# Performance work log

Hardware: AMD Instinct MI355X
Metric: run time of the kernel (lower is better)

Reference implementation:

```python
"""Two layers of a bidirectional hybrid encoder trunk with conditioning.

Each layer applies three sub-layers, each pre-normalised with RMSNorm and
adaLN-modulated (shift, scale, gate) by a per-sequence condition c:
  1. half-step SwiGLU FFN (macaron, residual weight 1/2)
  2. parallel head-group token mixing: ONE combined input projection whose
     columns are split between a Fourier group (FNet: real part of the 2-D DFT
     over positions x channels of each 128-channel group, then a per-group
     linear map) and a dilated sliding-window attention group (LongNet mixture
     of (window, dilation) = (128,1),(512,4),(2048,16), centred, rotary q/k,
     branches merged by softmax-denominator weights). Each group's output is
     RMS-normalised with its own gain, the groups are concatenated and sent
     through ONE output projection.
  3. half-step SwiGLU FFN (macaron, residual weight 1/2)
A final RMSNorm with gain is applied after the last layer.

Inputs:  x (BATCH, SEQ, D_MODEL) float32, c (BATCH, D_MODEL) float32, weights.
Output:  (BATCH, SEQ, D_MODEL).
"""
import jax, jax.numpy as jnp
from jax import lax

D_MODEL = 2048
BATCH = 4
SEQ = 4096
DEPTH = 2

D_MIX = D_MODEL
D_FOURIER = D_MIX // 2
D_ATTN = D_MIX - D_FOURIER
HEAD_DIM = 128
N_FOURIER_GROUPS = D_FOURIER // HEAD_DIM
N_HEADS = D_ATTN // HEAD_DIM
DILATED_PATTERNS = ((128, 1), (512, 4), (2048, 16))
ROPE_THETA = 10000.0
D_FF = 5632
N_MOD = 9
EPS = 1e-6
MASK_VALUE = -1e30


def rms_norm(x, gain=None):
    xf = x.astype(jnp.float32)
    y = xf * lax.rsqrt(jnp.mean(xf * xf, axis=-1, keepdims=True) + EPS)
    if gain is not None:
        y = y * gain.astype(jnp.float32)
    return y.astype(x.dtype)


def modulate(h, shift, scale):
    return h * (1.0 + scale[:, None, :]) + shift[:, None, :]


def swiglu(h, w_gu, w_down):
    g, u = jnp.split(h @ w_gu, 2, axis=-1)
    return (jax.nn.silu(g) * u) @ w_down


def rope(t, positions):
    half = HEAD_DIM // 2
    inv_freq = ROPE_THETA ** (-jnp.arange(half, dtype=jnp.float32) / half)
    ang = positions.astype(jnp.float32)[:, None] * inv_freq[None, :]
    cos = jnp.cos(ang)[None, :, None, :]
    sin = jnp.sin(ang)[None, :, None, :]
    t1, t2 = t[..., :half], t[..., half:]
    return jnp.concatenate([t1 * cos - t2 * sin, t2 * cos + t1 * sin], axis=-1)


def dilated_branch(q, k, v, window, dilation):
    """Centred dilated window attention: query p attends to p + j*dilation,
    |j| <= (window/2)/dilation. Keys are gathered by stride (positions with
    equal residue mod dilation form a subsequence), then a banded block
    sweep is done on each subsequence. Returns normalised output (B,S,H,Dh)
    and log softmax denominator (B,S,H)."""
    B, S, H, Dh = q.shape
    L = S // dilation
    reach = (window // 2) // dilation
    blk = reach
    nb = -(-L // blk)
    Lp = nb * blk

    def to_sub(a):
        return a.reshape(B, L, dilation, H, Dh).transpose(0, 2, 3, 1, 4)

    qs = jnp.pad(to_sub(q), ((0, 0), (0, 0), (0, 0), (0, Lp - L), (0, 0)))
    qs = qs.reshape(B, dilation, H, nb, blk, Dh)

    def key_bands(a):
        ap = jnp.pad(to_sub(a), ((0, 0), (0, 0), (0, 0), (blk, Lp - L + blk), (0, 0)))
        ap = ap.reshape(B, dilation, H, nb + 2, blk, Dh)
        return jnp.concatenate([ap[:, :, :, :-2], ap[:, :, :, 1:-1], ap[:, :, :, 2:]], axis=4)

    kb = key_bands(k)
    vb = key_bands(v)
    t_q = jnp.arange(nb)[:, None, None] * blk + jnp.arange(blk)[None, :, None]
    t_k = (jnp.arange(nb)[:, None, None] - 1) * blk + jnp.arange(3 * blk)[None, None, :]
    valid = (jnp.abs(t_q - t_k) <= reach) & (t_k >= 0) & (t_k < L)

    s = jnp.einsum('brhnid,brhnjd->brhnij', qs, kb) * (Dh ** -0.5)
    s = jnp.where(valid, s, MASK_VALUE)
    m = jnp.max(s, axis=-1, keepdims=True)
    p = jnp.exp(s - m)
    l = jnp.sum(p, axis=-1, keepdims=True)
    o = jnp.einsum('brhnij,brhnjd->brhnid', p, vb) / l
    lse = (m + jnp.log(l))[..., 0]
    o = o.reshape(B, dilation, H, Lp, Dh)[:, :, :, :L].transpose(0, 3, 1, 2, 4).reshape(B, S, H, Dh)
    lse = lse.reshape(B, dilation, H, Lp)[:, :, :, :L].transpose(0, 3, 1, 2).reshape(B, S, H)
    return o, lse


def hybrid_mixer(h, w_in, w_fourier, g_fourier_out, g_attn_out, w_out):
    B, S, _ = h.shape
    proj = h @ w_in
    u, q, k, v = jnp.split(proj, [D_FOURIER, D_FOURIER + D_ATTN, D_FOURIER + 2 * D_ATTN], axis=-1)

    u = u.reshape(B, S, N_FOURIER_GROUPS, HEAD_DIM).astype(jnp.float32)
    f = jnp.fft.fft2(u, axes=(1, 3), norm="ortho").real
    y_f = jnp.einsum('bsgc,gce->bsge', f, w_fourier.astype(jnp.float32)).reshape(B, S, D_FOURIER)

    pos = jnp.arange(S)
    q = rope(q.reshape(B, S, N_HEADS, HEAD_DIM).astype(jnp.float32), pos)
    k = rope(k.reshape(B, S, N_HEADS, HEAD_DIM).astype(jnp.float32), pos)
    v = v.reshape(B, S, N_HEADS, HEAD_DIM).astype(jnp.float32)
    branches = [dilated_branch(q, k, v, w, d) for (w, d) in DILATED_PATTERNS]
    outs = jnp.stack([b[0] for b in branches], axis=0)
    lses = jnp.stack([b[1] for b in branches], axis=0)
    wts = jax.nn.softmax(lses, axis=0)
    y_a = jnp.einsum('pbsh,pbshd->bshd', wts, outs).reshape(B, S, D_ATTN)

    y = jnp.concatenate([rms_norm(y_f, g_fourier_out), rms_norm(y_a, g_attn_out)], axis=-1)
    return y.astype(h.dtype) @ w_out


def setup_inputs(seed: int = 0) -> dict:
    key = jax.random.key(seed)
    ks = jax.random.split(key, 16)
    f32 = jnp.float32
    n = lambda k, shape, s: jax.random.normal(k, shape, f32) * s
    return {
        "x": n(ks[0], (BATCH, SEQ, D_MODEL), 1.0),
        "c": n(ks[1], (BATCH, D_MODEL), 1.0),
        "w_ada": n(ks[2], (DEPTH, D_MODEL, N_MOD * D_MODEL), D_MODEL ** -0.5),
        "b_ada": n(ks[3], (DEPTH, N_MOD * D_MODEL), 0.01),
        "w_ffn1_gu": n(ks[4], (DEPTH, D_MODEL, 2 * D_FF), D_MODEL ** -0.5),
        "w_ffn1_down": n(ks[5], (DEPTH, D_FF, D_MODEL), D_FF ** -0.5),
        "w_mix_in": n(ks[6], (DEPTH, D_MODEL, D_FOURIER + 3 * D_ATTN), D_MODEL ** -0.5),
        "w_fourier": n(ks[7], (DEPTH, N_FOURIER_GROUPS, HEAD_DIM, HEAD_DIM), HEAD_DIM ** -0.5),
        "g_fourier_out": 1.0 + n(ks[8], (DEPTH, D_FOURIER), 0.02),
        "g_attn_out": 1.0 + n(ks[9], (DEPTH, D_ATTN), 0.02),
        "w_mix_out": n(ks[10], (DEPTH, D_MIX, D_MODEL), D_MIX ** -0.5),
        "w_ffn2_gu": n(ks[11], (DEPTH, D_MODEL, 2 * D_FF), D_MODEL ** -0.5),
        "w_ffn2_down": n(ks[12], (DEPTH, D_FF, D_MODEL), D_FF ** -0.5),
        "g_final": 1.0 + n(ks[13], (D_MODEL,), 0.02),
    }


def reference(x, c, w_ada, b_ada, w_ffn1_gu, w_ffn1_down, w_mix_in, w_fourier,
              g_fourier_out, g_attn_out, w_mix_out, w_ffn2_gu, w_ffn2_down, g_final):
    c_act = jax.nn.silu(c)
    for l in range(DEPTH):
        mod = c_act @ w_ada[l] + b_ada[l]
        sh1, sc1, g1, sh2, sc2, g2, sh3, sc3, g3 = jnp.split(mod, N_MOD, axis=-1)
        h = modulate(rms_norm(x), sh1, sc1)
        x = x + 0.5 * g1[:, None, :] * swiglu(h, w_ffn1_gu[l], w_ffn1_down[l])
        h = modulate(rms_norm(x), sh2, sc2)
        x = x + g2[:, None, :] * hybrid_mixer(h, w_mix_in[l], w_fourier[l], g_fourier_out[l],
                                               g_attn_out[l], w_mix_out[l])
        h = modulate(rms_norm(x), sh3, sc3)
        x = x + 0.5 * g3[:, None, :] * swiglu(h, w_ffn2_gu[l], w_ffn2_down[l])
    return rms_norm(x, g_final)
```

## Files before the change

kernel.hip:

```cpp
#include <hip/hip_runtime.h>
#include <cstdio>
#include <cstdint>
namespace pg8 {
#define PG8_LAS __attribute__((address_space(3)))
typedef unsigned short bf16_t;
typedef short bf16x8 __attribute__((ext_vector_type(8)));
typedef float f32x4 __attribute__((ext_vector_type(4)));
typedef unsigned u32x4 __attribute__((ext_vector_type(4)));
constexpr int BM = 256, BK = 64, HALF = 128, HTB = HALF * BK * 2  , STAGE_BYTES = 8 * HTB, NXCD = 8, WGM = 8;

__host__ __device__ __forceinline__ int lds_byte(int r, int c) { const int st = (r >> 4) * 2 + (c >> 5), rr = r & 15, cc = c & 31, ob = rr * 64 + cc * 2; return st * 1024 + (ob ^ (((ob >> 9) & 1) << 5)); }
__host__ __device__ __forceinline__ void stage_rc(int b, int& R, int& C) { const int st = b / 1024, sb = b % 1024, swz = sb ^ (((sb >> 9) & 1) << 5); R = (st >> 1) * 16 + swz / 64; C = (st & 1) * 32 + (swz % 64) / 2; }
__host__ __device__ __forceinline__ int perm32(int rho) { const int n = rho >> 4, i = rho & 15; return 8 * (i >> 2) + 4 * n + (i & 3); }

struct Unit { int pm, pn; };
struct Gemm { const bf16_t* A; const bf16_t* Bt; int M, N, K; };

struct StaticOrder {
    int nM, nN, nwg, G, c;
    __host__ __device__ void init(int M, int N, int G_, int c_) { nM = M / BM; nN = N / BM; nwg = nM * nN; G = G_; c = c_; }
    __host__ __device__ bool next(int i, Unit& u) const {
        const long L = (long)i * G + c; if (L >= nwg) return false;
        int wgid = (int)L; { const int q = nwg / NXCD, r = nwg % NXCD, xcd = wgid % NXCD, off = wgid / NXCD; wgid = (xcd < r ? xcd * (q + 1) : r * (q + 1) + (xcd - r) * q) + off; }
        const int nig = WGM * nN, gid = wgid / nig, fm = gid * WGM, gsz = (nM - fm) < WGM ? (nM - fm) : WGM;
// ... 138 lines not shown
#undef PG8_WAIT_L
#undef PG8_BAR
#undef PG8_SCHED
}
}
constexpr int NWAVES = 8;
constexpr int BATCH = 4, SEQ = 4096, DM = 2048, FF = 5632, M = BATCH * SEQ, NH = 8, HD = 128, DF = 1024, DA = 1024, NMOD = 9, MODW = NMOD * DM;
constexpr float EPS = 1e-6f;
constexpr float QSCALE = 0.08838834764831845f * 1.4426950408889634f;

constexpr size_t MiB = 1u << 20;
constexpr size_t WS_CTL = 0, CTL_ZERO_BYTES = 1 * MiB;
constexpr size_t WS_MOD = 1 * MiB;
constexpr size_t WS_ROPE = 2 * MiB;
constexpr size_t WS_LSE = 6 * MiB;
constexpr size_t WS_YN = 7 * MiB + 768 * 1024;
constexpr size_t WS_NYQ = 7 * MiB + 512 * 1024;
constexpr size_t WS_PQ = 24 * MiB;
constexpr size_t WS_DMAT = 8 * MiB;
constexpr size_t WS_W = 72 * MiB;
constexpr size_t W_GU1 = 0, W_GU2 = 44 * MiB, W_D1 = 88 * MiB, W_D2 = 110 * MiB, W_F = 132 * MiB, W_QKV = 140 * MiB, W_OF = 152 * MiB, W_LAYER = 160 * MiB;
constexpr size_t WS_X = 392 * MiB;
constexpr size_t WS_H = 520 * MiB;
constexpr size_t WS_ACT = 584 * MiB;
constexpr size_t WS_UT = 760 * MiB;
constexpr size_t WS_HE = 792 * MiB;
constexpr size_t WS_HO = 1080 * MiB;
constexpr size_t WS_Q = 824 * MiB, WS_K = 856 * MiB, WS_V = 888 * MiB;
constexpr size_t WS_YF = 920 * MiB;
constexpr size_t WS_OP = 984 * MiB;
constexpr size_t WS_END = 1112 * MiB;
constexpr int CW_BAR = 4096;

constexpr int RING_BYTES = 131072;
constexpr int LDSCTL_OFF = RING_BYTES, MISC_OFF = LDSCTL_OFF + 320;
constexpr int LDS_BYTES = 147456;

#define GAS __attribute__((address_space(1)))
#define LAS __attribute__((address_space(3)))
typedef unsigned short bf16;
typedef unsigned v4u __attribute__((ext_vector_type(4)));
typedef unsigned v2u __attribute__((ext_vector_type(2)));
typedef float f32x4 __attribute__((ext_vector_type(4)));
typedef float f32x16 __attribute__((ext_vector_type(16)));
typedef short bf16x8 __attribute__((ext_vector_type(8)));
typedef short s16x4 __attribute__((ext_vector_type(4)));
typedef float f32x2_t __attribute__((ext_vector_type(2)));
typedef __bf16 bf16x2_t __attribute__((ext_vector_type(2)));
typedef GAS unsigned gu32;
#define LDS_WAIT() asm volatile("s_waitcnt lgkmcnt(0)" ::: "memory")
#define VM_WAIT() asm volatile("s_waitcnt vmcnt(0)" ::: "memory")
__device__ __forceinline__ unsigned pk2(float lo, float hi) { f32x2_t v = {lo, hi}; bf16x2_t b = __builtin_convertvector(v, bf16x2_t); return __builtin_bit_cast(unsigned, b); }
__device__ __forceinline__ v4u pk8(f32x4 a, f32x4 b) { v4u w; w.x = pk2(a[0], a[1]); w.y = pk2(a[2], a[3]); w.z = pk2(b[0], b[1]); w.w = pk2(b[2], b[3]); return w; }
__device__ __forceinline__ float bflo(unsigned u) { return __builtin_bit_cast(float, u << 16); }
__device__ __forceinline__ float bfhi(unsigned u) { return __builtin_bit_cast(float, u & 0xffff0000u); }
__device__ __forceinline__ float shfl_xor_f(float v, int o) {
    int l; asm volatile("v_mbcnt_lo_u32_b32 %0, -1, 0\n\tv_mbcnt_hi_u32_b32 %0, -1, %0" : "=v"(l));
    return __builtin_bit_cast(float, __builtin_amdgcn_ds_bpermute((l ^ o) << 2, __builtin_bit_cast(int, v)));
}
__device__ __forceinline__ float wave_sum(float v) {
#pragma unroll
    for (int o = 1; o < 64; o <<= 1) v += shfl_xor_f(v, o);
    return v;
}
#define XB_TMO      128
#define XB_XCNT(j)  (256  + 64 * (j))
#define XB_XSUB(j)  (1280 + 64 * (j))
#define XB_XGEN(j)  (2304 + 64 * (j))
#define XB_TOP      3328
#define XB_TOPGEN   3392
#define XCD_BAR_WORDS 3456
#define XB_SPIN_CAP (1u << 18)

__device__ __forceinline__ unsigned xb_ld(unsigned* p)              { return __hip_atomic_load(p, __ATOMIC_RELAXED, __HIP_MEMORY_SCOPE_AGENT); }
__device__ __forceinline__ unsigned xb_add(unsigned* p, unsigned v) { return __hip_atomic_fetch_add(p, v, __ATOMIC_RELAXED, __HIP_MEMORY_SCOPE_AGENT); }
__device__ __forceinline__ unsigned xb_xcc_id() { return (unsigned)__builtin_amdgcn_s_getreg((3 << 11) | 20) & 0xFu; }
#define XB_SPIN(cond, bar) do { unsigned _sp = 0; while (cond) { __builtin_amdgcn_s_sleep(1); \
    if ((++_sp & 255u) == 0u) { if (xb_ld(&(bar)[XB_TMO])) break; if (_sp > XB_SPIN_CAP) { atomicAdd(&(bar)[XB_TMO], 1u); break; } } } } while (0)

struct XcdBarrier {
    unsigned* bar; unsigned x;
    volatile LAS unsigned* st;
    int wv;
};
__device__ __forceinline__ int xb_lane() { int l; asm volatile("v_mbcnt_lo_u32_b32 %0, -1, 0\n\tv_mbcnt_hi_u32_b32 %0, -1, %0" : "=v"(l)); return l; }

__device__ __forceinline__ XcdBarrier xcd_barrier_post(unsigned* bar, volatile LAS unsigned* st) {
    XcdBarrier b; b.bar = bar; b.x = xb_xcc_id(); b.st = st; b.wv = 0;
    if (threadIdx.x == 0) (void)xb_add(&bar[XB_XCNT(b.x)], 1u);
    return b;
}
__device__ __forceinline__ void xcd_barrier_complete(unsigned* bar, unsigned x, unsigned& nloc, unsigned& nx) {
    const unsigned G = gridDim.x * gridDim.y * gridDim.z;
    unsigned sum, cnt, mine, sp = 0u;
    for (;;) {
        sum = 0u; cnt = 0u; mine = 0u;
#pragma unroll
        for (unsigned j = 0; j < 16; ++j) { const unsigned c = xb_ld(&bar[XB_XCNT(j)]); sum += c; cnt += (c > 0u) ? 1u : 0u; mine = (j == x) ? c : mine; }
        if (sum == G) break;
        __builtin_amdgcn_s_sleep(1);
        if ((++sp & 255u) == 0u) { if (xb_ld(&bar[XB_TMO])) break; if (sp > XB_SPIN_CAP) { atomicAdd(&bar[XB_TMO], 1u); break; } }
    }
    nloc = mine > 0u ? mine : 1u; nx = cnt > 0u ? cnt : 1u;
}

__device__ __forceinline__ void xcd_barrier(const XcdBarrier& b) {
// ... 91 lines not shown
#undef ER_PIN
#undef ER_PROC
        } else {
#pragma unroll
        for (int ai = 0; ai < 2; ++ai) {
            v4u xr[4][2][2];
#pragma unroll
            for (int m = 0; m < 4; ++m)
#pragma unroll
                for (int bj = 0; bj < 2; ++bj) { const int row = row0 + ai * 128 + m * 16; const unsigned offi = (unsigned)(row * DM + col0 + bj * 128);
                    xr[m][bj][0] = *(const v4u*)((const float*)xin + offi); xr[m][bj][1] = *(const v4u*)((const float*)xin + offi + 4); }
            asm volatile("s_waitcnt vmcnt(0)" ::: "memory");
#pragma unroll
            for (int m = 0; m < 4; ++m) {
                const int row = row0 + ai * 128 + m * 16;
#pragma unroll
                for (int bj = 0; bj < 2; ++bj) { const unsigned off = (unsigned)(row * DM + col0 + bj * 128);
                    const f32x4 x0 = __builtin_bit_cast(f32x4, xr[m][bj][0]), x1 = __builtin_bit_cast(f32x4, xr[m][bj][1]);
                    *(v4u*)(xout + off) = pk8(x0 + gv[bj][0] * acc[ai][bj][m][0], x1 + gv[bj][1] * acc[ai][bj][m][1]); }
            }
            asm volatile("" ::: "memory");
        }
        }
    }
};
struct EpiUT {
    static constexpr bool PERM = true, AFTER_DRAIN = false, MIDK = false;
    bf16* UT;
    __device__ __forceinline__ void operator()(const accv (&acc)[2][2][4][2], const pg8::Unit& u, int wr, int wc, int fr, int fq) const {
        const int r0 = u.pm * 256 + wr * 64 + fr, c0 = u.pn * 256 + wc * 32 + 8 * fq;
#pragma unroll
        for (int ai = 0; ai < 2; ++ai)
#pragma unroll
            for (int m = 0; m < 4; ++m) { const int ch = r0 + ai * 128 + m * 16;
#pragma unroll
                for (int bj = 0; bj < 2; ++bj) { const int tok = c0 + bj * 128, b = tok >> 11, par = (tok >> 10) & 1, jp = tok & 1023;
                    *(v4u*)(UT + (unsigned)(par * (4096 * 1024) + (b * 1024 + ch) * 1024 + jp)) = pk8(acc[ai][bj][m][0], acc[ai][bj][m][1]); } }
    }
};
struct EpiQKV {
    static constexpr bool PERM = true, AFTER_DRAIN = false, MIDK = false;
    bf16 *Q, *K, *V; const float *rc, *rs;
    __device__ __forceinline__ void operator()(const accv (&acc)[2][2][4][2], const pg8::Unit& u, int wr, int wc, int fr, int fq) const {
        const int sect = u.pn >> 2, t = u.pn & 3, row0 = u.pm * 256 + wr * 64 + fr, j0 = wc * 32 + 8 * fq;
        if (sect == 2) {
#pragma unroll
            for (int ai = 0; ai < 2; ++ai)
#pragma unroll
                for (int m = 0; m < 4; ++m) { const int row = row0 + ai * 128 + m * 16;
#pragma unroll
                    for (int bj = 0; bj < 2; ++bj) *(v4u*)(V + (unsigned)(row * 1024 + t * 256 + bj * 128 + j0)) = pk8(acc[ai][bj][m][0], acc[ai][bj][m][1]); }
        } else {
            const int head = 2 * t + (j0 >> 6), d0 = j0 & 63; bf16* dst = sect ? K : Q; const float sc = sect ? 1.f : QSCALE;
            f32x4 tb[8][4];
#define EQ_LOAD(g_) do { const int pos_ = (row0 + ((g_) >> 2) * 128 + ((g_) & 3) * 16) & 4095; \
                _Pragma("unroll") for (int n = 0; n < 2; ++n) { \
                    asm volatile("global_load_dwordx4 %0, %1, off" : "=v"(tb[g_][n]) : "v"(rc + (unsigned)(pos_ * 64 + d0 + 4 * n)) : "memory"); \
                    asm volatile("global_load_dwordx4 %0, %1, off" : "=v"(tb[g_][2 + n]) : "v"(rs + (unsigned)(pos_ * 64 + d0 + 4 * n)) : "memory"); } } while (0)
#define EQ_PROC(g_) do { asm volatile("" : "+v"(tb[g_][0]), "+v"(tb[g_][1]), "+v"(tb[g_][2]), "+v"(tb[g_][3])); \
                const int ai = (g_) >> 2, m = (g_) & 3, row = row0 + ai * 128 + m * 16; f32x4 o1[2], o2[2]; \
                _Pragma("unroll") for (int n = 0; n < 2; ++n) { const f32x4 cv = tb[g_][n], sv = tb[g_][2 + n], x1 = acc[ai][0][m][n], x2 = acc[ai][1][m][n]; \
                    o1[n] = (x1 * cv - x2 * sv) * sc; o2[n] = (x2 * cv + x1 * sv) * sc; } \
                bf16* p = dst + (unsigned)(row * 1024 + head * 128 + d0); \
                *(v4u*)p = pk8(o1[0], o1[1]); *(v4u*)(p + 64) = pk8(o2[0], o2[1]); } while (0)
            EQ_LOAD(0); EQ_LOAD(1);
            asm volatile("s_waitcnt vmcnt(4)" ::: "memory"); EQ_PROC(0); EQ_LOAD(2);
            asm volatile("s_waitcnt vmcnt(6)" ::: "memory"); EQ_PROC(1); EQ_LOAD(3);
            asm volatile("s_waitcnt vmcnt(6)" ::: "memory"); EQ_PROC(2); EQ_LOAD(4);
            asm volatile("s_waitcnt vmcnt(6)" ::: "memory"); EQ_PROC(3); EQ_LOAD(5);
            asm volatile("s_waitcnt vmcnt(6)" ::: "memory"); EQ_PROC(4); EQ_LOAD(6);
            asm volatile("s_waitcnt vmcnt(6)" ::: "memory"); EQ_PROC(5); EQ_LOAD(7);
            asm volatile("s_waitcnt vmcnt(6)" ::: "memory"); EQ_PROC(6);
            asm volatile("s_waitcnt vmcnt(2)" ::: "memory"); EQ_PROC(7);
            asm volatile("" ::: "memory");
#undef EQ_LOAD
#undef EQ_PROC
        }
    }
};
struct EpiPQ {
    static constexpr bool PERM = true, AFTER_DRAIN = false, MIDK = false;
    float* O;
    __device__ __forceinline__ void operator()(const accv (&acc)[2][2][4][2], const pg8::Unit& u, int wr, int wc, int fr, int fq) const {
        const int row0 = u.pm * 256 + wr * 64 + fr, col0 = u.pn * 256 + wc * 32 + 8 * fq;
#pragma unroll
        for (int ai = 0; ai < 2; ++ai)
#pragma unroll
            for (int m = 0; m < 4; ++m)
#pragma unroll
                for (int bj = 0; bj < 2; ++bj) { float* p = O + (unsigned)((row0 + ai * 128 + m * 16) * 4096 + col0 + bj * 128); *(f32x4*)p = acc[ai][bj][m][0]; *(f32x4*)(p + 4) = acc[ai][bj][m][1]; }
    }
};

template <int XF32> __device__ __forceinline__ void ld_row8(const void* rowp, int lane, int j, f32x4& a, f32x4& b) {
    if (XF32) { const f32x4* p = (const f32x4*)rowp + 2 * (lane + 64 * j); a = p[0]; b = p[1]; }
    else { const v4u xv = ((const v4u*)rowp)[lane + 64 * j]; a = (f32x4){bflo(xv[0]), bfhi(xv[0]), bflo(xv[1]), bfhi(xv[1])}; b = (f32x4){bflo(xv[2]), bfhi(xv[2]), bflo(xv[3]), bfhi(xv[3])}; }
}
__device__ __forceinline__ float ssq8(const f32x4& a, const f32x4& b) { return ((a[0] * a[0] + a[1] * a[1]) + (a[2] * a[2] + a[3] * a[3])) + ((b[0] * b[0] + b[1] * b[1]) + (b[2] * b[2] + b[3] * b[3])); }
__device__ __forceinline__ void p0_mod(LAS unsigned char* lds, const float* c, const float* w_ada, const float* b_ada, float* mod, int tid, int wave, int lane, int G) {
    LAS float* sl = (LAS float*)lds;
    LAS float* red = (LAS float*)(lds + 32768);
    for (int i = tid; i < 4 * DM; i += NWAVES * 64) { const float v = c[i]; sl[i] = v / (1.f + expf(-v)); }
    __syncthreads();
    for (int w = blockIdx.x; w < 256; w += G) {
        const int cg0 = 144 * w, l = cg0 / MODW, n0 = cg0 % MODW;
        if (lane < 36) {
            const float* Wp = w_ada + (size_t)l * DM * MODW + (size_t)(wave * 256) * MODW + n0 + 4 * lane;
            f32x4 a0 = {0.f, 0.f, 0.f, 0.f}, a1 = a0, a2 = a0, a3 = a0;
#pragma unroll 8
            for (int k = 0; k < 256; ++k) { const f32x4 wv = *(const f32x4*)(Wp + (size_t)k * MODW); const int kk = wave * 256 + k;
                a0 += wv * sl[kk]; a1 += wv * sl[DM + kk]; a2 += wv * sl[2 * DM + kk]; a3 += wv * sl[3 * DM + kk]; }
            LAS float* r = red + (wave * 36 + lane) * 16;
            *(LAS f32x4*)(r) = a0; *(LAS f32x4*)(r + 4) = a1; *(LAS f32x4*)(r + 8) = a2; *(LAS f32x4*)(r + 12) = a3;
        }
        __syncthreads();
        if (tid < 144) { const int ls = tid >> 2, cp = tid & 3;
#pragma unroll
            for (int b = 0; b < 4; ++b) { float s = b_ada[(size_t)l * MODW + n0 + tid];
#pragma unroll
                for (int v = 0; v < 8; ++v) s += red[(v * 36 + ls) * 16 + b * 4 + cp];
                mod[((size_t)l * 4 + b) * MODW + n0 + tid] = s; } }
        __syncthreads();
    }
}
__device__ __forceinline__ void p0_fold(LAS unsigned char* lds, const float* w_mix_in, const float* w_fourier, unsigned char* wsW, int tid, int G) {
    LAS float* tab = (LAS float*)lds;
    LAS float* Mx = (LAS float*)(lds + 512);
    LAS float* Wb = (LAS float*)(lds + 512 + 65536);
    const int lane = tid & 63, wv = tid >> 6, r32 = lane & 31, hi = lane >> 5;
    if (tid < 128) tab[tid] = cospif((float)tid * (1.f / 64.f)) * 0.08838834764831845f;
    __syncthreads();
    for (int w = blockIdx.x; w < 256; w += G) {
        const int combo = w >> 3, l = combo >> 4, g = (combo >> 1) & 7, part = combo & 1;
        const float* Wf = w_fourier + ((size_t)(l * 8 + g) * 128) * 128;
        { f32x16 acc[2];
#pragma unroll
          for (int tt = 0; tt < 2; ++tt)
#pragma unroll
              for (int i = 0; i < 16; ++i) acc[tt][i] = 0.f;
          for (int half = 0; half < 2; ++half) {
#pragma unroll
              for (int q = 0; q < 4; ++q) { const int i = tid + 512 * q, kk = i >> 5, c4 = i & 31;
                  *(LAS f32x4*)(Wb + kk * 128 + 4 * c4) = *(const f32x4*)(Wf + (size_t)(64 * half + kk) * 128 + 4 * c4); }
// ... 117 lines not shown
}
__device__ __forceinline__ void norm_mod_fold_phase(const bf16* x, const float* modl, int ch_shift, int ch_scale, bf16* H, bf16* HE, bf16* HO, int gw, int NGW, int lane) {
    for (int blk = gw; blk < BATCH * 512; blk += NGW) {
        const int b = blk >> 9, t0 = (blk & 511) * 4;
        const f32x4* shp = (const f32x4*)(modl + (size_t)b * MODW + ch_shift * DM); const f32x4* scp = (const f32x4*)(modl + (size_t)b * MODW + ch_scale * DM);
        f32x4 sh[4][2], sc[4][2];
#pragma unroll
        for (int j = 0; j < 4; ++j)
#pragma unroll
            for (int q = 0; q < 2; ++q) { sh[j][q] = shp[2 * (lane + 64 * j) + q]; sc[j][q] = scp[2 * (lane + 64 * j) + q] + 1.f; }
        for (int tt = 0; tt < 4; ++tt) {
            const int t = t0 + tt, ra = t, rb = t ? SEQ - t : SEQ / 2;
            const bf16* xa = x + (size_t)(b * SEQ + ra) * DM; const bf16* xb = x + (size_t)(b * SEQ + rb) * DM;
            f32x4 va[4][2], vb[4][2]; float sa = 0.f, sb = 0.f;
#pragma unroll
            for (int j = 0; j < 4; ++j) { ld_row8<0>(xa, lane, j, va[j][0], va[j][1]); ld_row8<0>(xb, lane, j, vb[j][0], vb[j][1]); }
#pragma unroll
            for (int j = 0; j < 4; ++j) { sa += ssq8(va[j][0], va[j][1]); sb += ssq8(vb[j][0], vb[j][1]); }
            const float ra_ = 1.f / sqrtf(wave_sum(sa) * (1.f / DM) + EPS), rb_ = 1.f / sqrtf(wave_sum(sb) * (1.f / DM) + EPS);
            v4u* oa = (v4u*)(H + (size_t)(b * SEQ + ra) * DM); v4u* ob = (v4u*)(H + (size_t)(b * SEQ + rb) * DM);
            const int fr_ = b * 2048 + (t & 1) * 1024 + (t >> 1);
            v4u* oe = (v4u*)(HE + (size_t)fr_ * DM); v4u* oo = (v4u*)(HO + (size_t)fr_ * DM);
            const f32x4 z4 = {0.f, 0.f, 0.f, 0.f};
#pragma unroll
            for (int j = 0; j < 4; ++j) { const f32x4 ya0 = va[j][0] * ra_ * sc[j][0] + sh[j][0], ya1 = va[j][1] * ra_ * sc[j][1] + sh[j][1], yb0 = vb[j][0] * rb_ * sc[j][0] + sh[j][0], yb1 = vb[j][1] * rb_ * sc[j][1] + sh[j][1];
                oa[lane + 64 * j] = pk8(ya0, ya1); ob[lane + 64 * j] = pk8(yb0, yb1);
                oe[lane + 64 * j] = t ? pk8(ya0 + yb0, ya1 + yb1) : pk8(ya0, ya1);
                oo[lane + 64 * j] = t ? pk8(ya0 - yb0, ya1 - yb1) : pk8(z4, z4); }
        }
    }
}
__device__ __forceinline__ void nyq_phase(const bf16* H, const bf16* WfT, float* nyq, int gw, int NGW, int lane) {
    for (int ch = gw; ch < 1024; ch += NGW) {
        const v4u* wp = (const v4u*)(WfT + (size_t)ch * DM) + lane; v4u wv[4];
#pragma unroll
        for (int j = 0; j < 4; ++j) wv[j] = wp[64 * j];
#pragma unroll
        for (int b = 0; b < 4; ++b) { const v4u* hp = (const v4u*)(H + (size_t)(b * SEQ + SEQ / 2) * DM) + lane; float s = 0.f;
#pragma unroll
            for (int j = 0; j < 4; ++j) { const v4u hv = hp[64 * j];
#pragma unroll
                for (int e = 0; e < 4; ++e) s += bflo(wv[j][e]) * bflo(hv[e]) + bfhi(wv[j][e]) * bfhi(hv[e]); }
            s = wave_sum(s); if (lane == 0) nyq[b * 1024 + ch] = s; }
    }
}
__device__ __forceinline__ void quarter_row_phase(const bf16* UTEe, const bf16* UTOo, float* yE, float* yO, int gw, int NGW, int lane) {
    for (int r = gw; r < 4096; r += NGW) { const v4u* pe = (const v4u*)(UTEe + (size_t)r * 1024) + lane; const v4u* po = (const v4u*)(UTOo + (size_t)r * 1024) + lane; float se = 0.f, so = 0.f;
#pragma unroll
        for (int q = 0; q < 2; ++q) { const v4u ve = pe[64 * q], vo = po[64 * q];
#pragma unroll
            for (int e = 0; e < 4; ++e) { se += bflo(ve[e]) - bfhi(ve[e]); so += bflo(vo[e]) - bfhi(vo[e]); } }
        se = wave_sum(se); so = wave_sum(so); if (lane == 0) { yE[r] = se * (1.f / 64.f); yO[r] = so * (1.f / 64.f); } }
}
__device__ __forceinline__ void ld16(const float* p, f32x4 (&v)[4]) { v[0] = ((const f32x4*)p)[0]; v[1] = ((const f32x4*)p)[1]; v[2] = ((const f32x4*)p)[2]; v[3] = ((const f32x4*)p)[3]; }
__device__ __forceinline__ void st_row_norm(bf16* Y, int row, int lane, const f32x4 (&y)[4]) {
    float ss = 0.f;
#pragma unroll
    for (int q = 0; q < 4; ++q) ss += (y[q][0] * y[q][0] + y[q][1] * y[q][1]) + (y[q][2] * y[q][2] + y[q][3] * y[q][3]);
    const float rs = 1.f / sqrtf(wave_sum(ss) * (1.f / 1024.f) + EPS);
    v4u* o = (v4u*)(Y + (size_t)row * 2048 + 16 * lane); o[0] = pk8(y[0] * rs, y[1] * rs); o[1] = pk8(y[2] * rs, y[3] * rs);
}
__device__ __forceinline__ void combine_phase(const float* PQ4, const float* nyq, const float* yE, const float* yO, const bf16* OP, const float* LSE, bf16* Y, int gw, int NGW, int lane) {
    for (int t = gw; t < BATCH * 1025; t += NGW) {
        const int b = t / 1025, k = t - b * 1025;
        f32x4 ep[4], op[4], eq[4], oq[4], n[4];
        const float sg = (k & 1) ? -1.f / 64.f : 1.f / 64.f;
#pragma unroll
        for (int q = 0; q < 4; ++q) n[q] = *(const f32x4*)(nyq + b * 1024 + 16 * lane + 4 * q) * sg;
        if (k < 1024) { const size_t off = (size_t)k * 4096 + b * 1024 + 16 * lane;
            ld16(PQ4 + off, ep); ld16(PQ4 + (size_t)1024 * 4096 + off, op); ld16(PQ4 + (size_t)2 * 1024 * 4096 + off, eq); ld16(PQ4 + (size_t)3 * 1024 * 4096 + off, oq);
        } else {
#pragma unroll
            for (int q = 0; q < 4; ++q) { ep[q] = *(const f32x4*)(yE + b * 1024 + 16 * lane + 4 * q); oq[q] = *(const f32x4*)(yO + b * 1024 + 16 * lane + 4 * q); op[q] = (f32x4){0.f, 0.f, 0.f, 0.f}; eq[q] = op[q]; } }
        f32x4 y[4];
#pragma unroll
        for (int q = 0; q < 4; ++q) y[q] = (ep[q] + op[q]) - (eq[q] + oq[q]) + n[q];
        st_row_norm(Y, b * SEQ + k, lane, y);
        if (k > 0) {
#pragma unroll
            for (int q = 0; q < 4; ++q) y[q] = (ep[q] + op[q]) + (eq[q] + oq[q]) + n[q];
            st_row_norm(Y, b * SEQ + SEQ - k, lane, y); }
        if (k < 1024) {
#pragma unroll
            for (int q = 0; q < 4; ++q) y[q] = (ep[q] - op[q]) - (oq[q] - eq[q]) + n[q];
            st_row_norm(Y, b * SEQ + SEQ / 2 - k, lane, y); }
        if (k > 0 && k < 1024) {
#pragma unroll
            for (int q = 0; q < 4; ++q) y[q] = (ep[q] - op[q]) + (oq[q] - eq[q]) + n[q];
            st_row_norm(Y, b * SEQ + SEQ / 2 + k, lane, y); }
    }
    for (int tok = gw; tok < M; tok += NGW) {
        const int h = lane >> 3;
        float l0 = LSE[(size_t)tok * 8 + h], l1 = LSE[(size_t)M * 8 + (size_t)tok * 8 + h], l2 = LSE[(size_t)2 * M * 8 + (size_t)tok * 8 + h];
        const v4u* a = (const v4u*)(OP + (size_t)tok * 1024 + 16 * lane); const v4u* bq = (const v4u*)(OP + (size_t)M * 1024 + (size_t)tok * 1024 + 16 * lane); const v4u* cq = (const v4u*)(OP + (size_t)2 * M * 1024 + (size_t)tok * 1024 + 16 * lane);
        const v4u a0 = a[0], a1 = a[1], b0 = bq[0], b1 = bq[1], c0 = cq[0], c1 = cq[1];
        const float lm = fmaxf(l0, fmaxf(l1, l2)); l0 = __builtin_amdgcn_exp2f(l0 - lm); l1 = __builtin_amdgcn_exp2f(l1 - lm); l2 = __builtin_amdgcn_exp2f(l2 - lm);
        const float iw = 1.f / (l0 + l1 + l2); l0 *= iw; l1 *= iw; l2 *= iw;
        float y[16]; float ss = 0.f;
#pragma unroll
        for (int j = 0; j < 4; ++j) { y[2 * j] = l0 * bflo(a0[j]) + l1 * bflo(b0[j]) + l2 * bflo(c0[j]); y[2 * j + 1] = l0 * bfhi(a0[j]) + l1 * bfhi(b0[j]) + l2 * bfhi(c0[j]);
            y[8 + 2 * j] = l0 * bflo(a1[j]) + l1 * bflo(b1[j]) + l2 * bflo(c1[j]); y[8 + 2 * j + 1] = l0 * bfhi(a1[j]) + l1 * bfhi(b1[j]) + l2 * bfhi(c1[j]); }
#pragma unroll
        for (int j = 0; j < 16; ++j) ss += y[j] * y[j];
        const float rs = 1.f / sqrtf(wave_sum(ss) * (1.f / 1024.f) + EPS);
        v4u o0, o1; o0.x = pk2(y[0] * rs, y[1] * rs); o0.y = pk2(y[2] * rs, y[3] * rs); o0.z = pk2(y[4] * rs, y[5] * rs); o0.w = pk2(y[6] * rs, y[7] * rs);
        o1.x = pk2(y[8] * rs, y[9] * rs); o1.y = pk2(y[10] * rs, y[11] * rs); o1.z = pk2(y[12] * rs, y[13] * rs); o1.w = pk2(y[14] * rs, y[15] * rs);
        v4u* o = (v4u*)(Y + (size_t)tok * 2048 + 1024 + 16 * lane); o[0] = o0; o[1] = o1;
    }
}
__device__ __forceinline__ void final_norm_phase(const bf16* x, const float* gain, float* out, int gw, int NGW, int lane) {
    f32x4 gv[4][2];
#pragma unroll
    for (int j = 0; j < 4; ++j)
#pragma unroll
        for (int q = 0; q < 2; ++q) gv[j][q] = ((const f32x4*)gain)[2 * (lane + 64 * j) + q];
// ... 140 lines not shown
                    for (int d = 0; d < 4; ++d) { const bf16x8 vt = {lo[s2][d][0], lo[s2][d][1], lo[s2][d][2], lo[s2][d][3], hh[s2][d][0], hh[s2][d][1], hh[s2][d][2], hh[s2][d][3]};
                        o[d] = __builtin_amdgcn_mfma_f32_32x32x16_bf16(vt, pa[s2], o[d], 0, 0, 0); }
            }
        }
    }
    AC_FINALIZE(NJOB - 1);
    asm volatile("s_waitcnt vmcnt(0) lgkmcnt(0)" ::: "memory");
    __builtin_amdgcn_s_barrier();
    asm volatile("" ::: "memory");
#undef AC_MAP
#undef AC_ISSUE
#undef AC_QLOAD
#undef AC_FINALIZE
}
__device__ __forceinline__ void attn_phase(LAS unsigned char* lds, const bf16* Q, const bf16* K, const bf16* V, bf16* OP, float* LSE, int wave, int lane, int bx, int G) {
    for (int item = bx; item < 256; item += G) {
        const int xg = item & 7, lw = item >> 3, bh = 4 * xg + (lw >> 3), b = bh >> 3, h = bh & 7, cseg = lw & 7;
        const size_t base = (size_t)b * SEQ * 1024 + h * 128;
        attn_chain(lds, Q + base, K + base, V + base, OP + base, LSE + (size_t)b * SEQ * 8 + h, 48 * cseg, wave, lane);
    }
}

struct Args { const float* in[14]; float* out; unsigned char* ws; };
__global__ void __launch_bounds__(NWAVES * 64, 2) hybrid_fwd(Args args) {
    extern __shared__ __attribute__((aligned(16))) unsigned char lds_raw[];
    LAS unsigned char* lds = (LAS unsigned char*)lds_raw;
    volatile LAS unsigned* MISC = (volatile LAS unsigned*)(lds + MISC_OFF);
    const int tid = threadIdx.x, lane = tid & 63, wave = __builtin_amdgcn_readfirstlane(tid >> 6);
    const int G = gridDim.x; const int bx = blockIdx.x; const int vcu = (G % 8 == 0) ? (bx % 8) * (G / 8) + bx / 8 : bx;
    const int gw = vcu * NWAVES + wave, NGW = G * NWAVES;
    unsigned char* ws = args.ws;
    gu32* ctl = (gu32*)(ws + WS_CTL);
    for (int u = tid; u < (LDS_BYTES - LDSCTL_OFF) / 4; u += NWAVES * 64) ((LAS unsigned*)(lds + LDSCTL_OFF))[u] = 0u;
    __syncthreads();
    XcdBarrier bar = xcd_barrier_post((unsigned*)(ctl + CW_BAR), MISC + 8); bar.wv = wave;
#define GRID_BAR() do { XcdBarrier b2_ = bar; b2_.x = xb_xcc_id(); { unsigned zb_ = 0u; asm volatile("" : "+s"(zb_)); b2_.bar = bar.bar + zb_; } xcd_barrier(b2_); } while (0)

    p0_mod(lds, args.in[1], args.in[2], args.in[3], (float*)(ws + WS_MOD), tid, wave, lane, G);
    p0_fold(lds, args.in[6], args.in[7], ws + WS_W, tid, G);
    p0_dmat(lds, (bf16*)(ws + WS_DMAT), tid, G);
    p0_weights(lds, args.in, ws + WS_W, gw, NGW, wave, lane);
    p0_rope((float*)(ws + WS_ROPE), (float*)(ws + WS_ROPE) + 4096 * 64, gw * 64 + lane, NGW * 64);
    GRID_BAR();

    for (int l = 0; l < 2; ++l) {
        unsigned zo_ = 0u; asm volatile("" : "+s"(zo_));
        unsigned char* wsl = args.ws + zo_;
        const int lane = xb_lane();
        int bxl = blockIdx.x, Gl = gridDim.x; asm volatile("" : "+s"(bxl), "+s"(Gl));
        const int bx = bxl, G = Gl, vcu = (G % 8 == 0) ? (bx % 8) * (G / 8) + bx / 8 : bx, gw = vcu * NWAVES + wave, NGW = G * NWAVES;
        float* mod = (float*)(wsl + WS_MOD);
        float* rc = (float*)(wsl + WS_ROPE); float* rsn = rc + 4096 * 64;
        float* LSE = (float*)(wsl + WS_LSE);
        bf16* Dm = (bf16*)(wsl + WS_DMAT); bf16* HE = (bf16*)(wsl + WS_HE); bf16* HO = (bf16*)(wsl + WS_HO); float* nyq = (float*)(wsl + WS_NYQ); float* yN = (float*)(wsl + WS_YN); float* PQ = (float*)(wsl + WS_ACT);
        bf16* X = (bf16*)(wsl + WS_X); bf16* H = (bf16*)(wsl + WS_H); bf16* ACT = (bf16*)(wsl + WS_ACT); bf16* UT = (bf16*)(wsl + WS_UT);
        bf16* Qb = (bf16*)(wsl + WS_Q); bf16* Kb = (bf16*)(wsl + WS_K); bf16* Vb = (bf16*)(wsl + WS_V); bf16* YF = (bf16*)(wsl + WS_YF); bf16* OP = (bf16*)(wsl + WS_OP);
        const float* modl = mod + (size_t)l * 4 * MODW;
        unsigned char* wl = wsl + WS_W + (size_t)l * W_LAYER;
        if (l == 0) norm_mod_phase<1>(args.in[0], modl, 0, 1, H, gw, NGW, xb_lane()); else norm_mod_phase<0>(X, modl, 0, 1, H, gw, NGW, xb_lane());
        GRID_BAR();
        { pg8::Gemm g{H, (const bf16*)(wl + W_GU1), M, 2 * FF, DM}; pg8::StaticOrderT<M, 2 * FF> S; S.init(G, bx);
          EpiSwiGLU E{ACT}; pg8::gemm_phase<EpiSwiGLU, pg8::StaticOrderT<M, 2 * FF>, true, true, DM>(lds, g, S, E, wave); }
        GRID_BAR();
        { pg8::Gemm g{ACT + (FF - 64), (const bf16*)(wl + W_D1) + (FF - 64), M, DM, FF}; pg8::StaticOrderT<M, DM, 4> S; S.init(G, bx);
          if (l == 0) { EpiResid<0, 1, 1> E{args.in[0], X, modl + 2 * DM, nullptr}; pg8::gemm_phase<EpiResid<0, 1, 1>, pg8::StaticOrderT<M, DM, 4>, true, true, FF, true>(lds, g, S, E, wave); }
          else { EpiResid<0, 1, 0> E{X, X, modl + 2 * DM, nullptr}; pg8::gemm_phase<EpiResid<0, 1, 0>, pg8::StaticOrderT<M, DM, 4>, true, true, FF, true>(lds, g, S, E, wave); } }
        GRID_BAR();
        norm_mod_fold_phase(X, modl, 3, 4, H, HE, HO, gw, NGW, xb_lane());
        GRID_BAR();
        { pg8::Gemm g{(const bf16*)(wl + W_F), HE, 1024, 8192, DM}; pg8::StaticOrderT<1024, 8192> S; S.init(G, bx);
          EpiUT E{UT}; pg8::gemm_phase<EpiUT, pg8::StaticOrderT<1024, 8192>, true, true, DM>(lds, g, S, E, wave); }
        { pg8::Gemm g{(const bf16*)(wl + W_F) + (size_t)1024 * DM, HO, 1024, 8192, DM}; pg8::StaticOrderT<1024, 8192> S; S.init(G, (bx + G / 2) % G);
          EpiUT E{UT + (size_t)2 * 4096 * 1024}; pg8::gemm_phase<EpiUT, pg8::StaticOrderT<1024, 8192>, true, true, DM>(lds, g, S, E, wave); }
        nyq_phase(H, (const bf16*)(wl + W_F), nyq, gw, NGW, xb_lane());
        { pg8::Gemm g{H, (const bf16*)(wl + W_QKV), M, 3072, DM}; pg8::StaticOrderT<M, 3072, 4> S; S.init(G, bx);
          EpiQKV E{Qb, Kb, Vb, rc, rsn}; pg8::gemm_phase<EpiQKV, pg8::StaticOrderT<M, 3072, 4>, true, true, DM>(lds, g, S, E, wave); }
        GRID_BAR();
#ifndef ATTN_REP
#define ATTN_REP 1
#endif
        for (int rep_ = 0; rep_ < ATTN_REP; ++rep_)
        attn_phase(lds, Qb, Kb, Vb, OP, LSE, wave, xb_lane(), bx, G);
        for (int mq = 0; mq < 4; ++mq) {
            pg8::Gemm g{Dm + (size_t)mq * 1024 * 1024, UT + (size_t)mq * 4096 * 1024, 1024, 4096, 1024}; pg8::StaticOrderT<1024, 4096> S; S.init(G, (bx + G - (G / 4) * mq) % G);
            EpiPQ E{PQ + (size_t)mq * 1024 * 4096}; pg8::gemm_phase<EpiPQ, pg8::StaticOrderT<1024, 4096>, true, true, 1024>(lds, g, S, E, wave); }
        quarter_row_phase(UT, UT + (size_t)3 * 4096 * 1024, yN, yN + 4096, gw, NGW, xb_lane());
        GRID_BAR();
        combine_phase(PQ, nyq, yN, yN + 4096, OP, LSE, YF, gw, NGW, xb_lane());
        GRID_BAR();
        { pg8::Gemm g{YF, (const bf16*)(wl + W_OF), M, DM, DM}; pg8::StaticOrderT<M, DM, 4> S; S.init(G, bx);
          EpiResid<0, 0, 0> E{X, X, modl + 5 * DM, nullptr}; pg8::gemm_phase<EpiResid<0, 0, 0>, pg8::StaticOrderT<M, DM, 4>, true, true, DM>(lds, g, S, E, wave); }
        GRID_BAR();
        norm_mod_phase<0>(X, modl, 6, 7, H, gw, NGW, xb_lane());
        GRID_BAR();
        { pg8::Gemm g{H, (const bf16*)(wl + W_GU2), M, 2 * FF, DM}; pg8::StaticOrderT<M, 2 * FF> S; S.init(G, bx);
          EpiSwiGLU E{ACT}; pg8::gemm_phase<EpiSwiGLU, pg8::StaticOrderT<M, 2 * FF>, true, true, DM>(lds, g, S, E, wave); }
        GRID_BAR();
        { pg8::Gemm g{ACT + (FF - 64), (const bf16*)(wl + W_D2) + (FF - 64), M, DM, FF}; pg8::StaticOrderT<M, DM, 4> S; S.init(G, bx);
          EpiResid<0, 1, 0> E{X, X, modl + 8 * DM, nullptr}; pg8::gemm_phase<EpiResid<0, 1, 0>, pg8::StaticOrderT<M, DM, 4>, true, true, FF, true>(lds, g, S, E, wave); }
        GRID_BAR();
    }
    { const int lane_f = xb_lane(); asm volatile("" ::: "memory");
      final_norm_phase((const bf16*)(ws + WS_X), args.in[13], args.out, gw, NGW, lane_f); }
}

extern "C" void kernel_launch(void* const* d_in, const int* in_sizes, int n_in, void* d_out, int out_size, void* d_ws, size_t ws_size, hipStream_t stream) {
    static int grid = 0;
// ... 19 lines not shown
```

Baseline: 5.212 ms.

## Store Fourier PQ intermediate in fp16 and simplify QKV rope epilogue loads

The Fourier PQ GEMM epilogue now writes fp16 instead of fp32, and the combine phase reads and unpacks fp16. This halves the bytes written and read for that large intermediate. Separately, the hand-pipelined inline-asm rope table loads in the QKV epilogue are replaced by plain loads inside a simple loop, leaving scheduling to the compiler. The fp16 storage loses precision and range compared with fp32, which could overflow for large DFT partial sums.

```diff
diff --git a/kernel.hip b/kernel.hip
--- a/kernel.hip
+++ b/kernel.hip
@@ -214,6 +214,10 @@
 #define VM_WAIT() asm volatile("s_waitcnt vmcnt(0)" ::: "memory")
 __device__ __forceinline__ unsigned pk2(float lo, float hi) { f32x2_t v = {lo, hi}; bf16x2_t b = __builtin_convertvector(v, bf16x2_t); return __builtin_bit_cast(unsigned, b); }
 __device__ __forceinline__ v4u pk8(f32x4 a, f32x4 b) { v4u w; w.x = pk2(a[0], a[1]); w.y = pk2(a[2], a[3]); w.z = pk2(b[0], b[1]); w.w = pk2(b[2], b[3]); return w; }
+typedef _Float16 h16x2_t __attribute__((ext_vector_type(2)));
+__device__ __forceinline__ unsigned pkh2(float lo, float hi) { const h16x2_t h = {(_Float16)lo, (_Float16)hi}; return __builtin_bit_cast(unsigned, h); }
+__device__ __forceinline__ v4u pkh8(f32x4 a, f32x4 b) { v4u w; w.x = pkh2(a[0], a[1]); w.y = pkh2(a[2], a[3]); w.z = pkh2(b[0], b[1]); w.w = pkh2(b[2], b[3]); return w; }
+__device__ __forceinline__ f32x4 uph4(unsigned u0, unsigned u1) { const h16x2_t a = __builtin_bit_cast(h16x2_t, u0), b = __builtin_bit_cast(h16x2_t, u1); return (f32x4){(float)a[0], (float)a[1], (float)b[0], (float)b[1]}; }
 __device__ __forceinline__ float bflo(unsigned u) { return __builtin_bit_cast(float, u << 16); }
 __device__ __forceinline__ float bfhi(unsigned u) { return __builtin_bit_cast(float, u & 0xffff0000u); }
 __device__ __forceinline__ float shfl_xor_f(float v, int o) {
@@ -411,35 +415,24 @@
                     for (int bj = 0; bj < 2; ++bj) *(v4u*)(V + (unsigned)(row * 1024 + t * 256 + bj * 128 + j0)) = pk8(acc[ai][bj][m][0], acc[ai][bj][m][1]); }
         } else {
             const int head = 2 * t + (j0 >> 6), d0 = j0 & 63; bf16* dst = sect ? K : Q; const float sc = sect ? 1.f : QSCALE;
-            f32x4 tb[8][4];
-#define EQ_LOAD(g_) do { const int pos_ = (row0 + ((g_) >> 2) * 128 + ((g_) & 3) * 16) & 4095; \
-                _Pragma("unroll") for (int n = 0; n < 2; ++n) { \
-                    asm volatile("global_load_dwordx4 %0, %1, off" : "=v"(tb[g_][n]) : "v"(rc + (unsigned)(pos_ * 64 + d0 + 4 * n)) : "memory"); \
-                    asm volatile("global_load_dwordx4 %0, %1, off" : "=v"(tb[g_][2 + n]) : "v"(rs + (unsigned)(pos_ * 64 + d0 + 4 * n)) : "memory"); } } while (0)
-#define EQ_PROC(g_) do { asm volatile("" : "+v"(tb[g_][0]), "+v"(tb[g_][1]), "+v"(tb[g_][2]), "+v"(tb[g_][3])); \
-                const int ai = (g_) >> 2, m = (g_) & 3, row = row0 + ai * 128 + m * 16; f32x4 o1[2], o2[2]; \
-                _Pragma("unroll") for (int n = 0; n < 2; ++n) { const f32x4 cv = tb[g_][n], sv = tb[g_][2 + n], x1 = acc[ai][0][m][n], x2 = acc[ai][1][m][n]; \
-                    o1[n] = (x1 * cv - x2 * sv) * sc; o2[n] = (x2 * cv + x1 * sv) * sc; } \
-                bf16* p = dst + (unsigned)(row * 1024 + head * 128 + d0); \
-                *(v4u*)p = pk8(o1[0], o1[1]); *(v4u*)(p + 64) = pk8(o2[0], o2[1]); } while (0)
-            EQ_LOAD(0); EQ_LOAD(1);
-            asm volatile("s_waitcnt vmcnt(4)" ::: "memory"); EQ_PROC(0); EQ_LOAD(2);
-            asm volatile("s_waitcnt vmcnt(6)" ::: "memory"); EQ_PROC(1); EQ_LOAD(3);
-            asm volatile("s_waitcnt vmcnt(6)" ::: "memory"); EQ_PROC(2); EQ_LOAD(4);
-            asm volatile("s_waitcnt vmcnt(6)" ::: "memory"); EQ_PROC(3); EQ_LOAD(5);
-            asm volatile("s_waitcnt vmcnt(6)" ::: "memory"); EQ_PROC(4); EQ_LOAD(6);
-            asm volatile("s_waitcnt vmcnt(6)" ::: "memory"); EQ_PROC(5); EQ_LOAD(7);
-            asm volatile("s_waitcnt vmcnt(6)" ::: "memory"); EQ_PROC(6);
-            asm volatile("s_waitcnt vmcnt(2)" ::: "memory"); EQ_PROC(7);
-            asm volatile("" ::: "memory");
-#undef EQ_LOAD
-#undef EQ_PROC
+#pragma unroll
+            for (int ai = 0; ai < 2; ++ai)
+#pragma unroll
+                for (int m = 0; m < 4; ++m) { const int row = row0 + ai * 128 + m * 16, pos = row & 4095;
+                    f32x4 o1[2], o2[2];
+#pragma unroll
+                    for (int n = 0; n < 2; ++n) { const f32x4 cv = *(const f32x4*)(rc + (unsigned)(pos * 64 + d0 + 4 * n)), sv = *(const f32x4*)(rs + (unsigned)(pos * 64 + d0 + 4 * n));
+                        const f32x4 x1 = acc[ai][0][m][n], x2 = acc[ai][1][m][n];
+                        o1[n] = (x1 * cv - x2 * sv) * sc; o2[n] = (x2 * cv + x1 * sv) * sc; }
+                    bf16* p = dst + (unsigned)(row * 1024 + head * 128 + d0);
+                    *(v4u*)p = pk8(o1[0], o1[1]); *(v4u*)(p + 64) = pk8(o2[0], o2[1]);
+                    asm volatile("" ::: "memory"); }
         }
     }
 };
 struct EpiPQ {
     static constexpr bool PERM = true, AFTER_DRAIN = false, MIDK = false;
-    float* O;
+    unsigned short* O;
     __device__ __forceinline__ void operator()(const accv (&acc)[2][2][4][2], const pg8::Unit& u, int wr, int wc, int fr, int fq) const {
         const int row0 = u.pm * 256 + wr * 64 + fr, col0 = u.pn * 256 + wc * 32 + 8 * fq;
 #pragma unroll
@@ -447,7 +440,7 @@
 #pragma unroll
             for (int m = 0; m < 4; ++m)
 #pragma unroll
-                for (int bj = 0; bj < 2; ++bj) { float* p = O + (unsigned)((row0 + ai * 128 + m * 16) * 4096 + col0 + bj * 128); *(f32x4*)p = acc[ai][bj][m][0]; *(f32x4*)(p + 4) = acc[ai][bj][m][1]; }
+                for (int bj = 0; bj < 2; ++bj) *(v4u*)(O + (unsigned)((row0 + ai * 128 + m * 16) * 4096 + col0 + bj * 128)) = pkh8(acc[ai][bj][m][0], acc[ai][bj][m][1]);
     }
 };
 
@@ -671,7 +664,7 @@
             for (int e = 0; e < 4; ++e) { se += bflo(ve[e]) - bfhi(ve[e]); so += bflo(vo[e]) - bfhi(vo[e]); } }
         se = wave_sum(se); so = wave_sum(so); if (lane == 0) { yE[r] = se * (1.f / 64.f); yO[r] = so * (1.f / 64.f); } }
 }
-__device__ __forceinline__ void ld16(const float* p, f32x4 (&v)[4]) { v[0] = ((const f32x4*)p)[0]; v[1] = ((const f32x4*)p)[1]; v[2] = ((const f32x4*)p)[2]; v[3] = ((const f32x4*)p)[3]; }
+__device__ __forceinline__ void ld16(const unsigned short* p, f32x4 (&v)[4]) { const v4u a = ((const v4u*)p)[0], b = ((const v4u*)p)[1]; v[0] = uph4(a.x, a.y); v[1] = uph4(a.z, a.w); v[2] = uph4(b.x, b.y); v[3] = uph4(b.z, b.w); }
 __device__ __forceinline__ void st_row_norm(bf16* Y, int row, int lane, const f32x4 (&y)[4]) {
     float ss = 0.f;
 #pragma unroll
@@ -679,7 +672,7 @@
     const float rs = 1.f / sqrtf(wave_sum(ss) * (1.f / 1024.f) + EPS);
     v4u* o = (v4u*)(Y + (size_t)row * 2048 + 16 * lane); o[0] = pk8(y[0] * rs, y[1] * rs); o[1] = pk8(y[2] * rs, y[3] * rs);
 }
-__device__ __forceinline__ void combine_phase(const float* PQ4, const float* nyq, const float* yE, const float* yO, const bf16* OP, const float* LSE, bf16* Y, int gw, int NGW, int lane) {
+__device__ __forceinline__ void combine_phase(const unsigned short* PQ4, const float* nyq, const float* yE, const float* yO, const bf16* OP, const float* LSE, bf16* Y, int gw, int NGW, int lane) {
     for (int t = gw; t < BATCH * 1025; t += NGW) {
         const int b = t / 1025, k = t - b * 1025;
         f32x4 ep[4], op[4], eq[4], oq[4], n[4];
@@ -926,7 +919,7 @@
         float* mod = (float*)(wsl + WS_MOD);
         float* rc = (float*)(wsl + WS_ROPE); float* rsn = rc + 4096 * 64;
         float* LSE = (float*)(wsl + WS_LSE);
-        bf16* Dm = (bf16*)(wsl + WS_DMAT); bf16* HE = (bf16*)(wsl + WS_HE); bf16* HO = (bf16*)(wsl + WS_HO); float* nyq = (float*)(wsl + WS_NYQ); float* yN = (float*)(wsl + WS_YN); float* PQ = (float*)(wsl + WS_ACT);
+        bf16* Dm = (bf16*)(wsl + WS_DMAT); bf16* HE = (bf16*)(wsl + WS_HE); bf16* HO = (bf16*)(wsl + WS_HO); float* nyq = (float*)(wsl + WS_NYQ); float* yN = (float*)(wsl + WS_YN); unsigned short* PQ = (unsigned short*)(wsl + WS_ACT);
         bf16* X = (bf16*)(wsl + WS_X); bf16* H = (bf16*)(wsl + WS_H); bf16* ACT = (bf16*)(wsl + WS_ACT); bf16* UT = (bf16*)(wsl + WS_UT);
         bf16* Qb = (bf16*)(wsl + WS_Q); bf16* Kb = (bf16*)(wsl + WS_K); bf16* Vb = (bf16*)(wsl + WS_V); bf16* YF = (bf16*)(wsl + WS_YF); bf16* OP = (bf16*)(wsl + WS_OP);
         const float* modl = mod + (size_t)l * 4 * MODW;
```

After: 5.175 ms. No clear change (-0.7%).
